# Performance work log

Measured on AMD Instinct MI355X. Metric: run time of the kernel, lower is better.

Reference implementation:

```python
import math
import jax
import jax.numpy as jnp
from jax import lax

D_MODEL = 2048
BATCH = 1
SEQ = 8192
DEPTH = 4
DEC_BATCH = 1
DEC_SEQ = 16384

N_EVEN = (DEPTH + 1) // 2
N_ODD = DEPTH // 2
EPS = 1e-6
Q_BLOCK = 128
GRID_W = 64
N_MEM = 256
D_FF = 5632

S5_WIDTH = D_MODEL // 2
S5_GROUP = 16
S5_GROUPS = S5_WIDTH // S5_GROUP
S5_STATE = 64
S5_DT_MIN = 1e-3
S5_DT_MAX = 1e-1
S5_LAMBDA_RE_MAX = -1e-4

DIFF_WIDTH = D_MODEL - S5_WIDTH
DIFF_HEAD = 64
DIFF_HEADS = DIFF_WIDTH // (2 * DIFF_HEAD)
DIFF_VHEAD = 2 * DIFF_HEAD
DIFF_SUBLN_EPS = 1e-5
EVEN_IN = S5_WIDTH + 3 * DIFF_WIDTH

GQA_HEAD = 128
GQA_HEADS = D_MODEL // GQA_HEAD
GQA_KV_HEADS = 4
GQA_GROUP = GQA_HEADS // GQA_KV_HEADS
ODD_IN = (GQA_HEADS + 2 * GQA_KV_HEADS) * GQA_HEAD
ROPE_AXIS = GQA_HEAD // 2
ROPE_THETA = 10000.0

X_HEADS = 4
X_HEAD = D_MODEL // X_HEADS


def rmsnorm(x, g, eps=EPS):
    xf = x.astype(jnp.float32)
    y = xf * lax.rsqrt(jnp.mean(xf * xf, axis=-1, keepdims=True) + eps)
    return (y * g.astype(jnp.float32)).astype(x.dtype)


def swiglu(h, w_gu, w_down):
    g, u = jnp.split(h @ w_gu, 2, axis=-1)
    return (jax.nn.silu(g) * u) @ w_down


def alibi_slopes(n):
    return jnp.asarray([2.0 ** (-8.0 * (i + 1) / n) for i in range(n)], dtype=jnp.float32)


def s5_combine(e1, e2):
    a1r, a1i, b1r, b1i = e1
    a2r, a2i, b2r, b2i = e2
    ar = a2r * a1r - a2i * a1i
    ai = a2r * a1i + a2i * a1r
    br = a2r * b1r - a2i * b1i + b2r
    bi = a2r * b1i + a2i * b1r + b2i
    return (ar, ai, br, bi)


def s5_mixer(u, lam_re, lam_im, log_dt, b_re, b_im, c_re, c_im, d_skip, glu_w, glu_b):
    bsz, L, _ = u.shape
    uf = u.astype(jnp.float32).reshape(bsz, L, S5_GROUPS, S5_GROUP)
    y = d_skip.astype(jnp.float32).reshape(S5_GROUPS, S5_GROUP) * uf
    for direction in range(2):
        lr = jnp.minimum(lam_re[direction].astype(jnp.float32), S5_LAMBDA_RE_MAX)
        li = lam_im[direction].astype(jnp.float32)
        dt = jnp.exp(log_dt[direction].astype(jnp.float32))[:, None]
        mag = jnp.exp(lr * dt)
        ab_re = mag * jnp.cos(li * dt)
        ab_im = mag * jnp.sin(li * dt)
        nr = ab_re - 1.0
        den = lr * lr + li * li
        f_re = ((nr * lr + ab_im * li) / den)[..., None]
        f_im = ((ab_im * lr - nr * li) / den)[..., None]
        br = b_re[direction].astype(jnp.float32)
        bi = b_im[direction].astype(jnp.float32)
        bb_re = f_re * br - f_im * bi
        bb_im = f_re * bi + f_im * br
        bu_re = jnp.einsum('blgh,gph->blgp', uf, bb_re)
        bu_im = jnp.einsum('blgh,gph->blgp', uf, bb_im)
        a_re = jnp.broadcast_to(ab_re, bu_re.shape)
        a_im = jnp.broadcast_to(ab_im, bu_im.shape)
        _, _, x_re, x_im = lax.associative_scan(
            s5_combine, (a_re, a_im, bu_re, bu_im), reverse=(direction == 1), axis=1)
        cr = c_re[direction].astype(jnp.float32)
        ci = c_im[direction].astype(jnp.float32)
        y = y + jnp.einsum('blgp,ghp->blgh', x_re, cr) - jnp.einsum('blgp,ghp->blgh', x_im, ci)
    y = y.reshape(bsz, L, S5_WIDTH).astype(u.dtype)
    g = jax.nn.gelu(y)
    return g * jax.nn.sigmoid(g @ glu_w + glu_b)


def diff_attention(q, k, v, lam, lambda_init, subln_g):
    bsz, H, _, L, d = q.shape
    nb = L // Q_BLOCK
    slopes = alibi_slopes(H)
    kpos = jnp.arange(L, dtype=jnp.int32)
    scale = d ** -0.5
    qb = q.reshape(bsz, H, 2, nb, Q_BLOCK, d).transpose(3, 0, 1, 2, 4, 5)
    starts = jnp.arange(nb, dtype=jnp.int32) * Q_BLOCK

    def block(args):
        qi, s0 = args
        qpos = s0 + jnp.arange(Q_BLOCK, dtype=jnp.int32)
        dist = jnp.abs(qpos[:, None] - kpos[None, :]).astype(jnp.float32)
        bias = -slopes[:, None, None] * dist
        s = jnp.einsum('bhmqd,bhmkd->bhmqk', qi, k,
                       preferred_element_type=jnp.float32) * scale + bias[None, :, None]
        p = jax.nn.softmax(s, axis=-1)
        a = p[:, :, 0] - lam * p[:, :, 1]
        return jnp.einsum('bhqk,bhke->bhqe', a.astype(v.dtype), v)

    o = lax.map(block, (qb, starts))
    o = o.transpose(1, 2, 0, 3, 4).reshape(bsz, H, L, 2 * d)
    return rmsnorm(o, subln_g, eps=DIFF_SUBLN_EPS) * (1.0 - lambda_init)


def even_mixer(h, w_in, w_out, lam_re, lam_im, log_dt, b_re, b_im, c_re, c_im, d_skip,
               glu_w, glu_b, lq1, lk1, lq2, lk2, subln_g, layer_idx):
    bsz, L, _ = h.shape
    z = h @ w_in
    u, q, k, v = jnp.split(z, [S5_WIDTH, S5_WIDTH + DIFF_WIDTH, S5_WIDTH + 2 * DIFF_WIDTH], axis=-1)
    ya = s5_mixer(u, lam_re, lam_im, log_dt, b_re, b_im, c_re, c_im, d_skip, glu_w, glu_b)
    q = q.reshape(bsz, L, DIFF_HEADS, 2, DIFF_HEAD).transpose(0, 2, 3, 1, 4)
    k = k.reshape(bsz, L, DIFF_HEADS, 2, DIFF_HEAD).transpose(0, 2, 3, 1, 4)
    v = v.reshape(bsz, L, DIFF_HEADS, DIFF_VHEAD).transpose(0, 2, 1, 3)
    lambda_init = 0.8 - 0.6 * math.exp(-0.3 * layer_idx)
    lam = (jnp.exp(jnp.sum(lq1.astype(jnp.float32) * lk1.astype(jnp.float32)))
           - jnp.exp(jnp.sum(lq2.astype(jnp.float32) * lk2.astype(jnp.float32))) + lambda_init)
    yb = diff_attention(q, k, v, lam, lambda_init, subln_g)
    yb = yb.transpose(0, 2, 1, 3).reshape(bsz, L, DIFF_WIDTH)
    return jnp.concatenate([ya, yb.astype(ya.dtype)], axis=-1) @ w_out


def axial_rope_tables(L):
    rows = L // GRID_W
    r = jnp.repeat(jnp.arange(rows, dtype=jnp.float32), GRID_W)
    c = jnp.tile(jnp.arange(GRID_W, dtype=jnp.float32), rows)
    inv = ROPE_THETA ** (-jnp.arange(0, ROPE_AXIS, 2, dtype=jnp.float32) / ROPE_AXIS)
    ang = jnp.stack([r[:, None] * inv, c[:, None] * inv], axis=1)
    return jnp.cos(ang), jnp.sin(ang)


def apply_axial_rope(x, cos, sin):
    xs = x.astype(jnp.float32).reshape(x.shape[:-1] + (2, 2, ROPE_AXIS // 2))
    x1 = xs[..., 0, :]
    x2 = xs[..., 1, :]
    o1 = x1 * cos - x2 * sin
    o2 = x2 * cos + x1 * sin
    return jnp.stack([o1, o2], axis=-2).reshape(x.shape).astype(x.dtype)


def gqa_attention(q, k, v):
    bsz, hk, g, L, d = q.shape
    nb = L // Q_BLOCK
    scale = d ** -0.5
    qb = q.reshape(bsz, hk, g, nb, Q_BLOCK, d).transpose(3, 0, 1, 2, 4, 5)

    def block(qi):
        s = jnp.einsum('bhgqd,bhkd->bhgqk', qi, k, preferred_element_type=jnp.float32) * scale
        p = jax.nn.softmax(s, axis=-1)
        return jnp.einsum('bhgqk,bhkd->bhgqd', p.astype(v.dtype), v)

    o = lax.map(block, qb)
    return o.transpose(1, 2, 3, 0, 4, 5).reshape(bsz, hk, g, L, d)


def odd_mixer(h, w_in, w_out, q_g, k_g, cos, sin):
    bsz, L, _ = h.shape
    z = h @ w_in
    q, k, v = jnp.split(z, [GQA_HEADS * GQA_HEAD, (GQA_HEADS + GQA_KV_HEADS) * GQA_HEAD], axis=-1)
    q = rmsnorm(q.reshape(bsz, L, GQA_HEADS, GQA_HEAD), q_g).transpose(0, 2, 1, 3)
    k = rmsnorm(k.reshape(bsz, L, GQA_KV_HEADS, GQA_HEAD), k_g).transpose(0, 2, 1, 3)
    v = v.reshape(bsz, L, GQA_KV_HEADS, GQA_HEAD).transpose(0, 2, 1, 3)
    q = apply_axial_rope(q, cos, sin).reshape(bsz, GQA_KV_HEADS, GQA_GROUP, L, GQA_HEAD)
    k = apply_axial_rope(k, cos, sin)
    o = gqa_attention(q, k, v)
    o = o.transpose(0, 3, 1, 2, 4).reshape(bsz, L, D_MODEL)
    return o @ w_out


def cross_attention(h, m, w_q, w_kv, w_o):
    bsz, L, _ = h.shape
    n = m.shape[1]
    q = (h @ w_q).reshape(bsz, L, X_HEADS, X_HEAD)
    k, v = jnp.split(m @ w_kv, 2, axis=-1)
    k = k.reshape(bsz, n, X_HEADS, X_HEAD)
    v = v.reshape(bsz, n, X_HEADS, X_HEAD)
    s = jnp.einsum('blhd,bnhd->bhln', q, k, preferred_element_type=jnp.float32) * (X_HEAD ** -0.5)
    p = jax.nn.softmax(s, axis=-1)
    o = jnp.einsum('bhln,bnhd->blhd', p.astype(v.dtype), v).reshape(bsz, L, D_MODEL)
    return o @ w_o


def encoder(x, mem, p):
    L = x.shape[1]
    cos, sin = axial_rope_tables(L)
    for l in range(DEPTH):
        x = x + 0.5 * swiglu(rmsnorm(x, p['ffn1_norm'][l]), p['ffn1_w_gu'][l], p['ffn1_w_down'][l])
        h = rmsnorm(x, p['mix_norm'][l])
        if l % 2 == 0:
            e = l // 2
            x = x + even_mixer(h, p['even_w_in'][e], p['even_w_out'][e],
                               p['s5_lambda_re'][e], p['s5_lambda_im'][e], p['s5_log_dt'][e],
                               p['s5_b_re'][e], p['s5_b_im'][e], p['s5_c_re'][e], p['s5_c_im'][e],
                               p['s5_d'][e], p['s5_glu_w'][e], p['s5_glu_b'][e],
                               p['diff_lambda_q1'][e], p['diff_lambda_k1'][e],
                               p['diff_lambda_q2'][e], p['diff_lambda_k2'][e],
                               p['diff_subln'][e], l)
        else:
            o = l // 2
            x = x + odd_mixer(h, p['odd_w_in'][o], p['odd_w_out'][o],
                              p['gqa_q_norm'][o], p['gqa_k_norm'][o], cos, sin)
        x = x + cross_attention(rmsnorm(x, p['cross_norm'][l]), rmsnorm(mem, p['mem_norm'][l]),
                                p['cross_w_q'][l], p['cross_w_kv'][l], p['cross_w_o'][l])
        x = x + 0.5 * swiglu(rmsnorm(x, p['ffn2_norm'][l]), p['ffn2_w_gu'][l], p['ffn2_w_down'][l])
    return rmsnorm(x, p['final_norm'])


def _dense(k, shape, fan_in):
    return jax.random.normal(k, shape, jnp.float32) * (fan_in ** -0.5)


# ... rest of the reference not shown
```

## Files before the change

kernel.hip:

```cpp
#include <hip/hip_runtime.h>
#include <cstdio>
#include <cstdint>

#define GAS __attribute__((address_space(1)))
#define LAS __attribute__((address_space(3)))
typedef unsigned short bf16_t;
typedef short bf16x8 __attribute__((ext_vector_type(8)));
typedef short s16x4 __attribute__((ext_vector_type(4)));
typedef float f32x2 __attribute__((ext_vector_type(2)));
typedef float f32x4 __attribute__((ext_vector_type(4)));
typedef float f32x8 __attribute__((ext_vector_type(8)));
typedef float f32x16 __attribute__((ext_vector_type(16)));
typedef unsigned u32x2 __attribute__((ext_vector_type(2)));
typedef unsigned u32x4 __attribute__((ext_vector_type(4)));
typedef GAS unsigned gu32;
#define RLX_AGENT __ATOMIC_RELAXED, __HIP_MEMORY_SCOPE_AGENT
#define LDS_WAIT() asm volatile("s_waitcnt lgkmcnt(0)" ::: "memory")
#define VM_WAIT() asm volatile("s_waitcnt vmcnt(0)" ::: "memory")
#define SBAR() __builtin_amdgcn_sched_barrier(0)

__device__ __forceinline__ unsigned cvt_pk_bf16(float lo, float hi) { unsigned r; asm volatile("v_cvt_pk_bf16_f32 %0, %1, %2" : "=v"(r) : "v"(lo), "v"(hi)); return r; }
__device__ __forceinline__ float bf2f(unsigned short b) { return __uint_as_float(((unsigned)b) << 16); }
__device__ __forceinline__ float bflo(unsigned w) { return __uint_as_float(w << 16); }
__device__ __forceinline__ float bfhi(unsigned w) { return __uint_as_float(w & 0xffff0000u); }
// ... 44 lines not shown
    }
    nloc = mine > 0u ? mine : 1u; nx = cnt > 0u ? cnt : 1u;
}
__device__ __forceinline__ void xcd_barrier(const XcdBarrier& b) {
    asm volatile("s_waitcnt vmcnt(0)" ::: "memory");
    __syncthreads();
    if (threadIdx.x == 0) {
        unsigned* bar = b.bar;
        __builtin_amdgcn_s_waitcnt(0);
        unsigned nloc = b.st[0], nx = b.st[1];
        if (nloc == 0u) { xcd_barrier_complete(bar, b.x, nloc, nx); b.st[0] = nloc; b.st[1] = nx; }
        const unsigned old = xb_add(&bar[XB_XSUB(b.x)], 1u);
        const unsigned gen = old / nloc;
        if (old + 1u == (gen + 1u) * nloc) {
            __builtin_amdgcn_fence(__ATOMIC_RELEASE, "agent");
            asm volatile("s_waitcnt vmcnt(0)" ::: "memory");
            const unsigned og = xb_add(&bar[XB_TOP], 1u);
            const unsigned tg = og / nx;
            if (og + 1u == (tg + 1u) * nx) xb_add(&bar[XB_TOPGEN], 1u);
            else XB_SPIN(xb_ld(&bar[XB_TOPGEN]) == tg, bar);
            __builtin_amdgcn_fence(__ATOMIC_ACQUIRE, "agent");
            xb_add(&bar[XB_XGEN(b.x)], 1u);
            asm volatile("s_waitcnt vmcnt(0)" ::: "memory");
        } else {
            XB_SPIN(xb_ld(&bar[XB_XGEN(b.x)]) == gen, bar);
            __builtin_amdgcn_fence(__ATOMIC_ACQUIRE, "agent");
            asm volatile("s_waitcnt vmcnt(0)" ::: "memory");
        }
    }
    __syncthreads();
}

namespace pg8 {
constexpr int BM = 256, BK = 64, HALF = 128, HTB = HALF * BK * 2, STAGE_BYTES = 8 * HTB, NXCD = 8, WGM = 8;
__host__ __device__ __forceinline__ int lds_byte(int r, int c) { const int st = (r >> 4) * 2 + (c >> 5), rr = r & 15, cc = c & 31, ob = rr * 64 + cc * 2; return st * 1024 + (ob ^ (((ob >> 9) & 1) << 5)); }
__host__ __device__ __forceinline__ void stage_rc(int b, int& R, int& C) { const int st = b / 1024, sb = b % 1024, swz = sb ^ (((sb >> 9) & 1) << 5); R = (st >> 1) * 16 + swz / 64; C = (st & 1) * 32 + (swz % 64) / 2; }
__host__ __device__ __forceinline__ int perm32(int rho) { const int n = rho >> 4, i = rho & 15; return 8 * (i >> 2) + 4 * n + (i & 3); }

struct Unit { int pm, pn, z; };
struct Enum {
    int nM, nN, nZ, nwg, G, c, rev;
    __device__ __forceinline__ void init(int nM_, int nN_, int nZ_, int G_, int c_) { nM = nM_; nN = nN_; nZ = nZ_; nwg = nM * nN * nZ; G = G_; c = c_; rev = 0; }
    __device__ __forceinline__ bool next(int i, Unit& u) const {
        const long L = (long)i * G + c; if (L >= nwg) return false;
        int wgid = (int)L; { const int q = nwg / NXCD, r = nwg % NXCD, xcd = wgid % NXCD, off = wgid / NXCD; wgid = (xcd < r ? xcd * (q + 1) : r * (q + 1) + (xcd - r) * q) + off; }
        const int per = nM * nN; u.z = wgid / per; wgid -= u.z * per;
        const int nig = WGM * nN, gid = wgid / nig, fm = gid * WGM, gsz = (nM - fm) < WGM ? (nM - fm) : WGM;
        u.pm = fm + ((wgid % nig) % gsz); u.pn = (wgid % nig) / gsz; if (rev) u.pm = nM - 1 - u.pm; return true;
    }
};

template <class Epi, class Sched>
__device__ __forceinline__ void gemm_phase(LAS unsigned char* lds, const int lda, const int ldb, const int K, const Sched& S, const Epi& E, const int tid) {
    const int wid = __builtin_amdgcn_readfirstlane(tid >> 6), lane = tid & 63, wr = wid >> 2, wc = wid & 3, fr = lane & 15, fq = lane >> 4;
    const int nt = K / BK;
    unsigned voffA[2], voffB[2];
#pragma unroll
    for (int i = 0; i < 2; ++i) { int R, C; stage_rc(tid * 16 + i * 8192, R, C); const int Rb = Epi::PERM ? ((R & ~31) + perm32(R & 31)) : R;
        voffA[i] = (unsigned)(R * lda + C) * 2u; voffB[i] = (unsigned)(Rb * ldb + C) * 2u; }
    const size_t kstep = (size_t)(BK * 2);
    const size_t hstepA = (size_t)HALF * lda * 2, hstepB = (size_t)HALF * ldb * 2;
    const unsigned ldsw = (unsigned)wid * 1024u;
    const int aoff = lds_byte(wr * 64 + fr, fq * 8), boff = lds_byte(wc * 32 + fr, fq * 8);
#define PG8_SA(b, h) (((b) * 2 + (h)) * HTB)
#define PG8_SB(b, h) ((4 + (b) * 2 + (h)) * HTB)
#define PG8_STAGE(bufoff, gbase, voff) do { _Pragma("unroll") for (int _i = 0; _i < 2; ++_i) \
        __builtin_amdgcn_global_load_lds((const unsigned*)((const char*)(gbase) + (voff)[_i]), (LAS unsigned*)(lds + (bufoff) + ldsw + _i * 8192), 16, 0, 0); } while (0)
#define PG8_LDA(dst, b, h) do { _Pragma("unroll") for (int m = 0; m < 4; ++m) _Pragma("unroll") for (int k = 0; k < 2; ++k) dst[m][k] = *(const LAS bf16x8*)(lds + PG8_SA(b, h) + aoff + m * 2048 + k * 1024); } while (0)
#define PG8_LDB(dst, b, h) do { _Pragma("unroll") for (int n = 0; n < 2; ++n) _Pragma("unroll") for (int k = 0; k < 2; ++k) dst[n][k] = *(const LAS bf16x8*)(lds + PG8_SB(b, h) + boff + n * 2048 + k * 1024); } while (0)
#define PG8_MMA(ai, bj, At, Bt) do { __builtin_amdgcn_s_setprio(1); _Pragma("unroll") for (int m = 0; m < 4; ++m) _Pragma("unroll") for (int n = 0; n < 2; ++n) _Pragma("unroll") for (int k = 0; k < 2; ++k) \
        acc[ai][bj][m][n] = __builtin_amdgcn_mfma_f32_16x16x32_bf16(Bt[n][k], At[m][k], acc[ai][bj][m][n], 0, 0, 0); __builtin_amdgcn_s_setprio(0); } while (0)
#define PG8_WAIT_V(n) asm volatile("s_waitcnt vmcnt(" #n ")" ::: "memory")
#define PG8_WAIT_L(n) asm volatile("s_waitcnt lgkmcnt(" #n ")" ::: "memory")
#define PG8_BAR __builtin_amdgcn_s_barrier()
#define PG8_SCHED __builtin_amdgcn_sched_barrier(0)
    Unit cur, nxt; int ui = 0;
    if (!S.next(0, cur)) return;
    f32x4 acc[2][2][4][2];
#pragma unroll
    for (int a = 0; a < 2; ++a)
// ... 547 lines not shown
    LAS float* scr = (LAS float*)(F.lds + F.wave * 16384);
    const int gw = F.bid * NWAVES + F.wave, NGW = F.G * NWAVES;
    constexpr int IT_GU = (DM / 64) * (2 * DFF / 32), IT_D = (DFF / 64) * (DM / 32), IT_WINE = (DM / 64) * (EVEN_IN / 32), IT_SQ = (DM / 64) * (DM / 32), IT_GLU = (S5W / 64) * (S5W / 32),
                  IT_WINO = (DM / 64) * (ODD_IN / 32), IT_KV = (DM / 64) * (2 * DM / 32);
    constexpr int N_GU = 8 * IT_GU, N_D = 8 * IT_D, N_WINE = 2 * IT_WINE, N_WOUTE = 2 * IT_SQ, N_GLU = 2 * IT_GLU, N_WINO = 2 * IT_WINO, N_WOUTO = 2 * IT_SQ, N_KV = 4 * IT_KV, N_WO = 4 * IT_SQ;
    constexpr int NITEMS = N_GU + N_D + N_WINE + N_WOUTE + N_GLU + N_WINO + N_WOUTO + N_KV + N_WO;
    for (int it = gw; it < NITEMS; it += NGW) {
        int r = it;
        if (r < N_GU) { const int w = r / IT_GU, l = w >> 1, f = w & 1; transpose_item<1>(F.in[f ? I_F2GU : I_F1GU] + (size_t)l * DM * 2 * DFF, DM, 2 * DFF, (bf16_t*)WSP(WS_WGU + w * SZ_WGU), scr, r % IT_GU, F.lane, F.in[f ? I_F2N : I_F1N] + l * DM); continue; } r -= N_GU;
        if (r < N_D) { const int w = r / IT_D, l = w >> 1, f = w & 1; transpose_item<0>(F.in[f ? I_F2D : I_F1D] + (size_t)l * DFF * DM, DFF, DM, (bf16_t*)WSP(WS_WD + w * SZ_WD), scr, r % IT_D, F.lane); continue; } r -= N_D;
        if (r < N_WINE) { const int e = r / IT_WINE; transpose_item<0>(F.in[I_EWIN] + (size_t)e * DM * EVEN_IN, DM, EVEN_IN, (bf16_t*)WSP(WS_WINE + e * SZ_WINE), scr, r % IT_WINE, F.lane, F.in[I_MIXN] + (2 * e) * DM); continue; } r -= N_WINE;
        if (r < N_WOUTE) { const int e = r / IT_SQ; transpose_item<0>(F.in[I_EWOUT] + (size_t)e * DM * DM, DM, DM, (bf16_t*)WSP(WS_WOUTE + e * SZ_SQ), scr, r % IT_SQ, F.lane); continue; } r -= N_WOUTE;
        if (r < N_GLU) { const int e = r / IT_GLU; transpose_item<0>(F.in[I_GLUW] + (size_t)e * S5W * S5W, S5W, S5W, (bf16_t*)WSP(WS_GLU + e * SZ_GLU), scr, r % IT_GLU, F.lane); continue; } r -= N_GLU;
        if (r < N_WINO) { const int o = r / IT_WINO; transpose_item<0>(F.in[I_OWIN] + (size_t)o * DM * ODD_IN, DM, ODD_IN, (bf16_t*)WSP(WS_WINO + o * SZ_WINO), scr, r % IT_WINO, F.lane, F.in[I_MIXN] + (2 * o + 1) * DM); continue; } r -= N_WINO;
        if (r < N_WOUTO) { const int o = r / IT_SQ; transpose_item<0>(F.in[I_OWOUT] + (size_t)o * DM * DM, DM, DM, (bf16_t*)WSP(WS_WOUTO + o * SZ_SQ), scr, r % IT_SQ, F.lane); continue; } r -= N_WOUTO;
        if (r < N_KV) { const int l = r / IT_KV; transpose_item<0>(F.in[I_CWKV] + (size_t)l * DM * 2 * DM, DM, 2 * DM, (bf16_t*)POOLP(PL_WKVT) + (size_t)l * 2 * DM * DM, scr, r % IT_KV, F.lane); continue; } r -= N_KV;
        { const int l = r / IT_SQ; transpose_item<0>(F.in[I_CWO] + (size_t)l * DM * DM, DM, DM, (bf16_t*)POOLP(PL_WOT) + (size_t)l * DM * DM, scr, r % IT_SQ, F.lane); }
    }
    convert_rows(F.in[I_CWQ], (bf16_t*)POOLP(PL_WQB), (size_t)4 * DM * DM / 8, (size_t)F.bid * NTHREADS + F.tid, (size_t)F.G * NTHREADS);
    for (int m = gw; m < 4 * 2 * NMEM; m += NGW) { const int l = m / (2 * NMEM), s = (m / NMEM) & 1, j = m % NMEM;
        rms_row_to_bf16(F.in[s ? I_MS : I_MP] + (size_t)j * DM, F.in[I_MN] + l * DM, (bf16_t*)POOLP(PL_MEMN) + (size_t)m * DM, nullptr, F.lane); }
    for (int m = gw; m < TT; m += NGW) { const float* src = m < T_P ? F.in[I_XP] + (size_t)m * DM : F.in[I_XS] + (size_t)(m - T_P) * DM;
        const f32x4* xr = (const f32x4*)src + F.lane; u32x2* bo = (u32x2*)((bf16_t*)WSP(WS_HB) + (size_t)m * DM) + F.lane; float s = 0.f;
        const int rr = m & 255, ai = rr >> 7, wr = (rr >> 6) & 1, mm = (rr >> 4) & 3, fr = rr & 15, cc = 4 * F.lane, bj = cc >> 7, wc = (cc >> 5) & 3, fq = (cc >> 3) & 3, n = (cc >> 2) & 1;
        unsigned* xl = (unsigned*)(WSP(WS_X) + (size_t)(m >> 8) * 8 * 65536) + ((size_t)((ai * 4 + mm) * 512 + (wr * 4 + wc) * 64 + fq * 16 + fr)) * 4 + bj * 2 + n;
#pragma unroll
        for (int j = 0; j < 8; ++j) { const f32x4 v = xr[64 * j]; unsigned a0, a1, lo; res_enc4(v, a0, a1, lo); bo[64 * j] = (u32x2){a0, a1}; xl[(size_t)j * 16384] = lo; s += (v.x * v.x + v.y * v.y) + (v.z * v.z + v.w * v.w); }
        s = wave_sum(s);
        if (F.lane < 8) ((float*)(WSP(WS_MISC) + MISC_PSS))[(size_t)m * 8 + F.lane] = F.lane == 0 ? s : 0.f; }
    { float* rope = (float*)(WSP(WS_MISC) + MISC_ROPE); const int gt = F.bid * NTHREADS + F.tid;
      if (gt < 256 * 32) { const int pos = gt >> 5, i = gt & 31; const float inv = powf(10000.0f, -(float)(2 * i) / 64.0f); float sn, cs; sincosf((float)pos * inv, &sn, &cs); rope[gt * 2] = cs; rope[gt * 2 + 1] = sn; }
      if (gt < 2) { float s1 = 0.f, s2 = 0.f; for (int q = 0; q < 64; ++q) { s1 += F.in[I_LQ1][gt * 64 + q] * F.in[I_LK1][gt * 64 + q]; s2 += F.in[I_LQ2][gt * 64 + q] * F.in[I_LK2][gt * 64 + q]; }
          const float linit = 0.8f - 0.6f * expf(-0.3f * (float)(2 * gt)); ((float*)(WSP(WS_MISC) + MISC_LAM))[gt * 2] = expf(s1) - expf(s2) + linit; ((float*)(WSP(WS_MISC) + MISC_LAM))[gt * 2 + 1] = linit; } }
    __syncthreads();
    for (int w = F.bid; w < 2 * S5G; w += F.G) s5_precompute_group(F, w / S5G, w % S5G);
}

#ifndef GQA_SDEPTH
#define GQA_SDEPTH 1
#endif
#ifndef DIFF_SDEPTH
#define DIFF_SDEPTH 1
#endif
#ifndef ATT_SETPRIO
#define ATT_SETPRIO 0
#endif
#if ATT_SETPRIO
#define ATT_PRIO(x) __builtin_amdgcn_s_setprio(x)
#else
#define ATT_PRIO(x) do {} while (0)
#endif
namespace att {
constexpr int NW = 8, QBLK = 32, KVBLK = 64, DV = 128;
constexpr float THR = 8.f;
__device__ __forceinline__ int crow(int r, int hi) { return (r & 3) + 8 * (r >> 2) + 4 * hi; }
template <int DQK> __device__ __forceinline__ int kswz(int row, int colB) { if (DQK == 128) return row * 256 + (colB ^ ((row & 7) << 4)); else return row * 128 + (colB ^ (((row >> 1) & 7) << 4)); }
__device__ __forceinline__ int v_st(int k, int c) { const int kk = (k & ~0xC) | ((k & 4) << 1) | ((k & 8) >> 1); return ((kk >> 3) * 4 + (c >> 5)) * 512 + ((kk & 7) * 32 + (c & 31)) * 2; }
__device__ __forceinline__ int v_rd_base(int lane) { return ((lane & 3) << 3) | (((lane >> 2) & 3) << 6) | (((lane >> 4) & 1) << 5) | (((lane >> 5) & 1) << 8); }
constexpr int v_rd_off(int d0, int ks, int half) { return d0 * 512 + ks * 4096 + half * 2048; }
template <int OFF> __device__ __forceinline__ s16x4 tr_read(int vb) { s16x4 r; asm volatile("ds_read_b64_tr_b16 %0, %1 offset:%2" : "=&v"(r) : "v"(vb), "i"(OFF) : "memory"); return r; }
template <int D0> __device__ __forceinline__ void pv_one(f32x16& od, int vb, bf16x8 pa0, bf16x8 pa1, bf16x8 pa2, bf16x8 pa3) {
  const s16x4 l0 = tr_read<v_rd_off(D0, 0, 0)>(vb), h0 = tr_read<v_rd_off(D0, 0, 1)>(vb), l1 = tr_read<v_rd_off(D0, 1, 0)>(vb), h1 = tr_read<v_rd_off(D0, 1, 1)>(vb);
  const s16x4 l2 = tr_read<v_rd_off(D0, 2, 0)>(vb), h2 = tr_read<v_rd_off(D0, 2, 1)>(vb), l3 = tr_read<v_rd_off(D0, 3, 0)>(vb), h3 = tr_read<v_rd_off(D0, 3, 1)>(vb);
  asm volatile("s_waitcnt lgkmcnt(0)" ::: "memory"); SBAR();
#define PK(L, H) (bf16x8){L[0], L[1], L[2], L[3], H[0], H[1], H[2], H[3]}
  ATT_PRIO(1);
  od = __builtin_amdgcn_mfma_f32_32x32x16_bf16(pa0, PK(l0, h0), od, 0, 0, 0);
  od = __builtin_amdgcn_mfma_f32_32x32x16_bf16(pa1, PK(l1, h1), od, 0, 0, 0);
// ... 90 lines not shown
  qkt<DQK, ALIBI>(pA0, pA1, K_lds, qr, r32, hi, qpos, sl); partialSM<DQK>(pA0, pA1, m_reg, mnA, alA);
  SLOAD(SO, KVBLK); if (SDEPTH == 2) { if (2 < NT) SLOAD(SE, 2 * KVBLK); }
  SWAIT(); SWRITE(1, SO); __syncthreads();
  _Pragma("unroll 1") for (int j = 1; j + 1 < NT; j += 2) {
    SBAR(); qkt<DQK, ALIBI>(pB0, pB1, K_lds + SHM_K, qr, r32, hi, qpos - (float)(j * KVBLK), sl);
    finishSM(pA0, pA1, alA, l_reg, pa0, pa1, pa2, pa3); SBAR();
    SLOAD(SO, (j + SDEPTH) * KVBLK); SBAR();
    pv_d0(o, vb0, pa0, pa1, pa2, pa3); partialSM<DQK>(pB0, pB1, m_reg, mnB, alB);
    __syncthreads(); SWAIT(); SWRITE(0, SE);
    RESC(alB); __syncthreads();
    SBAR(); qkt<DQK, ALIBI>(pA0, pA1, K_lds, qr, r32, hi, qpos - (float)((j + 1) * KVBLK), sl);
    finishSM(pB0, pB1, alB, l_reg, pa0, pa1, pa2, pa3); SBAR();
    if (SDEPTH == 1 || j + 3 < NT) SLOAD(SE, (j + 1 + SDEPTH) * KVBLK); SBAR();
    pv_d0(o, vb0 + SHM_V, pa0, pa1, pa2, pa3); partialSM<DQK>(pA0, pA1, m_reg, mnA, alA);
    __syncthreads(); SWAIT(); SWRITE(1, SO);
    RESC(alA); __syncthreads();
  }
  SBAR(); qkt<DQK, ALIBI>(pB0, pB1, K_lds + SHM_K, qr, r32, hi, qpos - (float)((NT - 1) * KVBLK), sl);
  finishSM(pA0, pA1, alA, l_reg, pa0, pa1, pa2, pa3); SBAR();
  pv_d0(o, vb0, pa0, pa1, pa2, pa3); partialSM<DQK>(pB0, pB1, m_reg, mnB, alB);
  __syncthreads(); RESC(alB);
  finishSM(pB0, pB1, alB, l_reg, pa0, pa1, pa2, pa3); SBAR();
  pv_d0(o, vb0 + SHM_V, pa0, pa1, pa2, pa3);
  if (hi == 0) li_l[r32] = l_reg; asm volatile("s_waitcnt lgkmcnt(0)" ::: "memory");
#pragma unroll
  for (int r = 0; r < 16; ++r) { const float rl = __builtin_amdgcn_rcpf(li_l[crow(r, hi)]);
#pragma unroll
    for (int d0 = 0; d0 < 4; ++d0) o[d0][r] *= rl; }
#undef SLOAD
#undef SWRITE
#undef SWAIT
#undef RESC
}
}

__device__ __forceinline__ void gqa_attn_phase(const Frame& F) {
    const bf16_t* Z = (const bf16_t*)POOLP(PL_Z); bf16_t* CAT = (bf16_t*)POOLP(PL_CAT);
    constexpr int NU_S = 16 * (T_S / 256), NU = NU_S + 16 * (T_P / 256);
    for (int L = F.bid; L < NU; L += F.G) {
        int tid = threadIdx.x; asm volatile("" : "+v"(tid));
        const int lane = tid & 63, r32 = lane & 31, hi = lane >> 5, wid = tid >> 6;
        int seq, head, qb;
        if (L < NU_S) { const int x = L & 7, r = L >> 3, kvh = x & 3, half = x >> 2; seq = 1; head = kvh * 4 + (r & 3); qb = half * 32 + (r >> 2); }
        else { const int Lp = L - NU_S, x = Lp & 7, r = Lp >> 3, kvh = x & 3, half = x >> 2; seq = 0; head = kvh * 4 + (r & 3); qb = half * 16 + (r >> 2); }
        const int t0 = seq ? T_P : 0, slen = seq ? T_S : T_P, kvh = head >> 2;
        const bf16_t* Qw = Z + (size_t)(t0 + qb * 256 + wid * 32 + r32) * ZLD + head * 128 + hi * 8;
        const bf16_t* Kh = Z + (size_t)t0 * ZLD + 2048 + kvh * 128; const bf16_t* Vh = Z + (size_t)t0 * ZLD + 2560 + kvh * 128;
        f32x16 o[4];
        att::attn_pass<128, false, GQA_SDEPTH, ZLD>(Qw, Kh, Vh, slen, F.ldsg, o, 0.f, 0.f, tid);
        bf16_t* Ow = CAT + (size_t)(t0 + qb * 256 + wid * 32) * DM + head * 128;
#pragma unroll
        for (int r = 0; r < 16; ++r) { const int orow = att::crow(r, hi);
#pragma unroll
            for (int d0 = 0; d0 < 4; ++d0) Ow[(size_t)orow * DM + d0 * 32 + r32] = f2bf(o[d0][r]); }
    }
}

__device__ __forceinline__ void qk_bound_pass(const Frame& F, int e) {
    const bf16_t* Z = (const bf16_t*)POOLP(PL_Z); unsigned* ctl = (unsigned*)WSP(WS_CTL) + CW_QKB + e * 64;
    const int gw = F.bid * NWAVES + F.wave, NGW = F.G * NWAVES, lane = F.lane;
    float mx[2][2] = {{0.f, 0.f}, {0.f, 0.f}};
    for (int t = gw; t < TT; t += NGW) {
        const bf16_t* row = Z + (size_t)t * ZLD + lane * 16;
#pragma unroll
        for (int qk = 0; qk < 2; ++qk) { const u32x4 a = *(const u32x4*)(row + qk * 1024), b = *(const u32x4*)(row + qk * 1024 + 8);
            float s = bflo(a.x) * bflo(a.x) + bfhi(a.x) * bfhi(a.x) + bflo(a.y) * bflo(a.y) + bfhi(a.y) * bfhi(a.y) + bflo(a.z) * bflo(a.z) + bfhi(a.z) * bfhi(a.z) + bflo(a.w) * bflo(a.w) + bfhi(a.w) * bfhi(a.w)
// ... 59 lines not shown
        float ss[16];
#pragma unroll
        for (int r = 0; r < 16; ++r) ss[r] = 0.f;
#pragma unroll
        for (int d0 = 0; d0 < 4; ++d0) {
#pragma unroll
            for (int q = 0; q < 4; ++q) { const f32x4 s4 = st[d0 * 4 + q];
#pragma unroll
                for (int i = 0; i < 4; ++i) { const int r = 4 * q + i; const float a = s4[i] - lam * o[d0][r]; o[d0][r] = a; ss[r] += a * a; } }
            asm volatile("" ::: "memory"); }
#pragma unroll
        for (int r = 0; r < 16; ++r) { float s = ss[r]; s += __shfl_xor(s, 1); s += __shfl_xor(s, 2); s += __shfl_xor(s, 4); s += __shfl_xor(s, 8); s += __shfl_xor(s, 16);
            ss[r] = (1.0f - linit) / sqrtf(s * (1.f / 128.f) + SUBLN_EPS); }
        bf16_t* Ow = CAT + (size_t)(t0 + qb * 256 + wid * 32) * DM + 1024 + head * 128;
#pragma unroll
        for (int d0 = 0; d0 < 4; ++d0) { const float gcol = sg[d0 * 32 + r32];
#pragma unroll
            for (int r = 0; r < 16; ++r) Ow[(size_t)att::crow(r, hi) * DM + d0 * 32 + r32] = f2bf(o[d0][r] * ss[r] * gcol); }
    }
}

constexpr int PH_BASE = 3, PH_PER = 16, PH_END = PH_BASE + 8 * PH_PER - 1;
__host__ __device__ inline bool phase_exists(int pid) {
    if (pid < PH_BASE) return true;
    const int hl = (pid - PH_BASE) / PH_PER, k = (pid - PH_BASE) % PH_PER, f = hl & 1, l = hl >> 1;
    if (k <= 1) return true;
    if (k == 14) return hl == 7;
    if (k == 15 || f == 1 || k == 2 || k == 10 || k == 12) return false;
    if ((l & 1) && (k == 6 || k == 7 || k == 8)) return false;
    return true;
}

__device__ __forceinline__ bool fresh_frame(Frame& F) { int t = threadIdx.x; asm volatile("" : "+v"(t)); F.tid = t; F.lane = t & 63; F.wave = __builtin_amdgcn_readfirstlane(t >> 6); return true; }
__global__ void __launch_bounds__(NTHREADS, 2) fwd_kernel(Args args) {
    extern __shared__ __attribute__((aligned(16))) unsigned char lds[];
    Frame F;
    F.lds = (LAS unsigned char*)lds; F.ldsg = (char*)lds;
    F.MISC = (volatile LAS unsigned*)(F.lds + MISC_OFF);
    F.tid = threadIdx.x; F.lane = F.tid & 63; F.wave = __builtin_amdgcn_readfirstlane(F.tid >> 6);
    F.G = gridDim.x; F.bid = blockIdx.x; F.in = args.in; F.x = args.out; F.ws = args.ws;
    for (int u = F.tid; u < (LDS_BYTES - RING_BYTES) / 4; u += NTHREADS) ((LAS unsigned*)(F.lds + RING_BYTES))[u] = 0u;
    __syncthreads();
    XcdBarrier bar = xcd_barrier_post((unsigned*)(F.ws + WS_CTL) + CW_BAR + args.li * XCD_BAR_WORDS, F.MISC + 8);
    const int lo = args.ph_lo, hi = args.ph_hi;
#define PH(p) (lo <= (p) && (p) < hi && fresh_frame(F))
#define ENDPH(p) do { if ((p) + 1 < hi) xcd_barrier(bar); } while (0)
    float* const PSS = (float*)(F.ws + WS_MISC + MISC_PSS);
    const int rep = args.pad;
#ifdef PROBE_K
#define RSCALE(s) (rep == 0 ? (s) : 0.0f)
#else
#define RSCALE(s) (s)
#endif

    if (PH(0)) { prologue_phase(F); ENDPH(0); }
    if (PH(1)) {
        auto S = make_sched(F, POOLP(PL_MEMN), DM, POOLP(PL_WKVT), DM, 256, 2 * DM, 8, ZKv{});
        EpiBf16<0> E{(bf16_t*)POOLP(PL_KVB), 2 * DM, (size_t)256 * 2 * DM, 0, 0, nullptr, nullptr, nullptr};
        pg8::gemm_phase(F.lds, DM, DM, DM, S, E, F.tid); ENDPH(1);
    }
    if (PH(2)) {
        { auto S = make_sched(F, POOLP(PL_KVB), 2 * DM, POOLP(PL_WQB), DM, 256, DM, 32, ZKf{});
          EpiBf16<2> E{(bf16_t*)WSP(WS_KF), DM, (size_t)256 * DM, 0, 0, F.in[I_CN], nullptr, nullptr};
          pg8::gemm_phase(F.lds, 2 * DM, DM, 512, S, E, F.tid); }
        { auto S = make_sched(F, POOLP(PL_WOT), DM, POOLP(PL_KVB), 2 * DM, DM, 256, 32, ZVw{});
          EpiBf16<0> E{(bf16_t*)WSP(WS_VWT), 1024, (size_t)DM * 1024, 256, 2, nullptr, nullptr, nullptr};
          pg8::gemm_phase(F.lds, DM, 2 * DM, 512, S, E, F.tid); }
        ENDPH(2);
    }
    for (int hl = 0; hl < 8; ++hl) {
        const int l = hl >> 1, f = hl & 1, pb = PH_BASE + hl * PH_PER, eo = l >> 1;
        const bool even = (l & 1) == 0;
        if (PH(pb + 0)) {
            auto S = make_sched(F, WSP(WS_HB), DM, WSP(WS_WGU + (size_t)hl * SZ_WGU), DM, TT, 2 * DFF, 1, ZNone{});
            EpiSwiglu E{F.ws, DFF, F.lds};
            pg8::gemm_phase(F.lds, DM, DM, DM, S, E, F.tid);
            ENDPH(pb + 0);
        }
        if (PH(pb + 1)) {
            auto S = make_sched(F, POOLP(PL_ACT), DFF, WSP(WS_WD + (size_t)hl * SZ_WD), DFF, TT, DM, 1, ZNone{});
            { EpiResidNorm E{RSCALE(0.5f), F.ws, (LAS float*)(F.lds + EXCH_OFF)}; pg8::gemm_phase(F.lds, DFF, DFF, DFF, S, E, F.tid); }
            ENDPH(pb + 1);
        }
        if (f == 0) {
            if (even) {
                if (PH(pb + 3)) {
                    auto S = make_sched(F, WSP(WS_HB), DM, WSP(WS_WINE + (size_t)eo * SZ_WINE), DM, TT, EVEN_IN, 1, ZNone{});
                    EpiWinEven E{F.ws, F.lds};
                    pg8::gemm_phase(F.lds, DM, DM, DM, S, E, F.tid);
                    ENDPH(pb + 3);
                }
                if (PH(pb + 4)) {
                    auto S = make_sched(F, POOLP(PL_UX), S5K2, WSP(WS_WST + (size_t)eo * 64 * SZ_WST), S5K1, NCH, S5NS, S5G, ZLin{(size_t)NCH * S5K2 * 2, SZ_WST});
                    EpiF32 E{(float*)POOLP(PL_SST), S5G * S5NS, (size_t)S5NS};
                    pg8::gemm_phase(F.lds, S5K2, S5K1, S5K1, S, E, F.tid);
                    qk_bound_pass(F, eo); ENDPH(pb + 4);
                }
                if (PH(pb + 5)) { s5_scan_phase(F, eo); ENDPH(pb + 5); }
                if (PH(pb + 6)) {
                    auto S = make_sched(F, POOLP(PL_UX), S5K2, WSP(WS_TG + (size_t)eo * 64 * SZ_TG), S5K2, NCH, S5K1, S5G, ZLin{(size_t)NCH * S5K2 * 2, SZ_TG});
                    EpiS5Out E{(bf16_t*)POOLP(PL_GB)};
                    pg8::gemm_phase(F.lds, S5K2, S5K2, S5K2, S, E, F.tid); ENDPH(pb + 6);
                }
                if (PH(pb + 7)) {
                    auto S = make_sched(F, POOLP(PL_GB), S5W, WSP(WS_GLU + (size_t)eo * SZ_GLU), S5W, TT, S5W, 1, ZNone{});
                    EpiGlu E{(const bf16_t*)POOLP(PL_GB), F.in[I_GLUB] + eo * S5W, (bf16_t*)POOLP(PL_CAT)};
                    pg8::gemm_phase(F.lds, S5W, S5W, S5W, S, E, F.tid); ENDPH(pb + 7);
                }
                if (PH(pb + 8)) { diff_attn_phase(F, eo, rep); ENDPH(pb + 8); }
            } else {
                if (PH(pb + 3)) {
                    auto S = make_sched(F, WSP(WS_HB), DM, WSP(WS_WINO + (size_t)eo * SZ_WINO), DM, TT, ODD_IN, 1, ZNone{});
                    EpiBf16<1> E{(bf16_t*)POOLP(PL_Z), ZLD, 0, 0, 0, nullptr, F.ws, F.lds};
                    pg8::gemm_phase(F.lds, DM, DM, DM, S, E, F.tid); ENDPH(pb + 3);
                }
                if (PH(pb + 4)) { qk_prep_phase(F, eo); ENDPH(pb + 4); }
                if (PH(pb + 5)) { gqa_attn_phase(F); ENDPH(pb + 5); }
            }
            if (PH(pb + 9)) {
                auto S = make_sched(F, POOLP(PL_CAT), DM, even ? WSP(WS_WOUTE + (size_t)eo * SZ_SQ) : WSP(WS_WOUTO + (size_t)eo * SZ_SQ), DM, TT, DM, 1, ZNone{});
                { EpiResidNorm E{RSCALE(1.0f), F.ws, (LAS float*)(F.lds + EXCH_OFF)}; pg8::gemm_phase(F.lds, DM, DM, DM, S, E, F.tid); }
                ENDPH(pb + 9);
            }
            if (PH(pb + 11)) {
                auto S = make_sched(F, WSP(WS_HB), DM, WSP(WS_KF + (size_t)l * 2 * SZ_KF), DM, TT, 1024, 1, ZNone{}); S.split = T_P / 256; S.bseq = SZ_KF;
                EpiCrossSm E{F.ws, (LAS f32x2*)(F.lds + EXCH_OFF), F.lds};
                pg8::gemm_phase(F.lds, DM, DM, DM, S, E, F.tid);
                ENDPH(pb + 11);
            }
            if (PH(pb + 13)) {
                auto S = make_sched(F, POOLP(PL_CP), 1024, WSP(WS_VWT + (size_t)l * 2 * SZ_KF), 1024, TT, DM, 1, ZNone{}); S.split = T_P / 256; S.bseq = SZ_KF;
                EpiResidNorm E{RSCALE(1.0f), F.ws, (LAS float*)(F.lds + EXCH_OFF)};
                pg8::gemm_phase(F.lds, 1024, 1024, 1024, S, E, F.tid); ENDPH(pb + 13);
            }
        }
        if (hl == 7 && PH(pb + 14)) { final_norm_phase(F, F.in[I_FINN]); ENDPH(pb + 14); }
    }
#undef PH
#undef ENDPH
}

#ifndef MK_PER_PHASE
#define MK_PER_PHASE 0
#endif
extern "C" void kernel_launch(void* const* d_in, const int* in_sizes, int n_in, void* d_out, int out_size, void* d_ws, size_t ws_size, hipStream_t stream) {
    static int grid = 0;
    if (grid == 0) {
        if (n_in != N_IN || out_size != TT * DM || ws_size < WS_END) { fprintf(stderr, "kernel_launch: unexpected shapes: n_in %d out %d ws %zu (need %zu)\n", n_in, out_size, ws_size, (size_t)WS_END); grid = -1; return; }
        int dev = 0, cus = 0, per_cu = 0;
        if (hipGetDevice(&dev) != hipSuccess || hipDeviceGetAttribute(&cus, hipDeviceAttributeMultiprocessorCount, dev) != hipSuccess) { grid = -1; return; }
        if (hipFuncSetAttribute((const void*)fwd_kernel, hipFuncAttributeMaxDynamicSharedMemorySize, LDS_BYTES) != hipSuccess) { fprintf(stderr, "kernel_launch: hipFuncSetAttribute failed\n"); grid = -1; return; }
        if (hipOccupancyMaxActiveBlocksPerMultiprocessor(&per_cu, (const void*)fwd_kernel, NTHREADS, LDS_BYTES) != hipSuccess || per_cu < 1) { fprintf(stderr, "kernel_launch: occupancy query says %d\n", per_cu); (void)hipGetLastError(); grid = -1; return; }
        grid = cus;
    }
    if (grid < 0) return;
    (void)hipMemsetAsync((char*)d_ws + WS_CTL, 0, CTL_BYTES, stream);
    Args a{};
    for (int i = 0; i < N_IN; ++i) a.in[i] = (const float*)d_in[i];
    a.out = (float*)d_out; a.ws = (unsigned char*)d_ws; a.pad = 0;
#if MK_PER_PHASE
    int li = 0;
    for (int p = 0; p < PH_END; ++p) { if (!phase_exists(p)) continue; a.ph_lo = p; a.ph_hi = p + 1; a.li = li++; a.pad = 0;
        hipLaunchKernelGGL(fwd_kernel, dim3(grid), dim3(NTHREADS), LDS_BYTES, stream, a);
#ifdef PROBE_K
        { const int kind = p < PH_BASE ? 100 + p : (p - PH_BASE) % PH_PER;
          if (kind == PROBE_K) for (int r = 1; r <= PROBE_REPS; ++r) { a.pad = r; hipLaunchKernelGGL(fwd_kernel, dim3(grid), dim3(NTHREADS), LDS_BYTES, stream, a); } }
// ... 10 lines not shown
```

Baseline: 22.73 ms.

## Shrink GEMM tile-group width, overlap S5 precompute, drop a grid barrier

Lowers the GEMM workgroup M-grouping width from 8 to 4 and makes it a per-schedule field, so the SwiGLU gate/up GEMM can use its own value. Moves the S5 per-group precompute out of the setup phase into the tail of the memory KV GEMM phase, with blocks assigned in reverse so idle blocks pick it up. Removes the grid-wide barrier between the GLU GEMM phase and the differential-attention phase when both run in the same launch. Also adds an unused three-stage attention pass template. The barrier removal relies on diff attention not reading GLU output produced by other blocks, and the new grouping changes L2 reuse of the tiles.

```diff
diff --git a/kernel.hip b/kernel.hip
--- a/kernel.hip
+++ b/kernel.hip
@@ -100,20 +100,20 @@
 }
 
 namespace pg8 {
-constexpr int BM = 256, BK = 64, HALF = 128, HTB = HALF * BK * 2, STAGE_BYTES = 8 * HTB, NXCD = 8, WGM = 8;
+constexpr int BM = 256, BK = 64, HALF = 128, HTB = HALF * BK * 2, STAGE_BYTES = 8 * HTB, NXCD = 8, WGM = 4;
 __host__ __device__ __forceinline__ int lds_byte(int r, int c) { const int st = (r >> 4) * 2 + (c >> 5), rr = r & 15, cc = c & 31, ob = rr * 64 + cc * 2; return st * 1024 + (ob ^ (((ob >> 9) & 1) << 5)); }
 __host__ __device__ __forceinline__ void stage_rc(int b, int& R, int& C) { const int st = b / 1024, sb = b % 1024, swz = sb ^ (((sb >> 9) & 1) << 5); R = (st >> 1) * 16 + swz / 64; C = (st & 1) * 32 + (swz % 64) / 2; }
 __host__ __device__ __forceinline__ int perm32(int rho) { const int n = rho >> 4, i = rho & 15; return 8 * (i >> 2) + 4 * n + (i & 3); }
 
 struct Unit { int pm, pn, z; };
 struct Enum {
-    int nM, nN, nZ, nwg, G, c, rev;
-    __device__ __forceinline__ void init(int nM_, int nN_, int nZ_, int G_, int c_) { nM = nM_; nN = nN_; nZ = nZ_; nwg = nM * nN * nZ; G = G_; c = c_; rev = 0; }
+    int nM, nN, nZ, nwg, G, c, rev, wgm;
+    __device__ __forceinline__ void init(int nM_, int nN_, int nZ_, int G_, int c_) { nM = nM_; nN = nN_; nZ = nZ_; nwg = nM * nN * nZ; G = G_; c = c_; rev = 0; wgm = WGM; }
     __device__ __forceinline__ bool next(int i, Unit& u) const {
         const long L = (long)i * G + c; if (L >= nwg) return false;
         int wgid = (int)L; { const int q = nwg / NXCD, r = nwg % NXCD, xcd = wgid % NXCD, off = wgid / NXCD; wgid = (xcd < r ? xcd * (q + 1) : r * (q + 1) + (xcd - r) * q) + off; }
         const int per = nM * nN; u.z = wgid / per; wgid -= u.z * per;
-        const int nig = WGM * nN, gid = wgid / nig, fm = gid * WGM, gsz = (nM - fm) < WGM ? (nM - fm) : WGM;
+        const int nig = wgm * nN, gid = wgid / nig, fm = gid * wgm, gsz = (nM - fm) < wgm ? (nM - fm) : wgm;
         u.pm = fm + ((wgid % nig) % gsz); u.pn = (wgid % nig) / gsz; if (rev) u.pm = nM - 1 - u.pm; return true;
     }
 };
@@ -727,8 +727,9 @@
       if (gt < 256 * 32) { const int pos = gt >> 5, i = gt & 31; const float inv = powf(10000.0f, -(float)(2 * i) / 64.0f); float sn, cs; sincosf((float)pos * inv, &sn, &cs); rope[gt * 2] = cs; rope[gt * 2 + 1] = sn; }
       if (gt < 2) { float s1 = 0.f, s2 = 0.f; for (int q = 0; q < 64; ++q) { s1 += F.in[I_LQ1][gt * 64 + q] * F.in[I_LK1][gt * 64 + q]; s2 += F.in[I_LQ2][gt * 64 + q] * F.in[I_LK2][gt * 64 + q]; }
           const float linit = 0.8f - 0.6f * expf(-0.3f * (float)(2 * gt)); ((float*)(WSP(WS_MISC) + MISC_LAM))[gt * 2] = expf(s1) - expf(s2) + linit; ((float*)(WSP(WS_MISC) + MISC_LAM))[gt * 2 + 1] = linit; } }
-    __syncthreads();
-    for (int w = F.bid; w < 2 * S5G; w += F.G) s5_precompute_group(F, w / S5G, w % S5G);
+}
+__device__ __forceinline__ void s5_precompute_phase(const Frame& F) {
+    for (int w = F.G - 1 - F.bid; w < 2 * S5G; w += F.G) s5_precompute_group(F, w / S5G, w % S5G);
 }
 
 #ifndef GQA_SDEPTH
@@ -885,6 +886,60 @@
 #undef SWAIT
 #undef RESC
 }
+template <int DQK, bool ALIBI, int LDKV>
+__device__ __forceinline__ void attn_pass3(const bf16_t* __restrict__ Qw, const bf16_t* __restrict__ Kh, const bf16_t* __restrict__ Vh, int seq, char* lds, f32x16 (&o)[4], float qpos, float sl, int tid) {
+  constexpr int SHM_V = KVBLK * DV * 2, SHM_K = KVBLK * DQK * 2;
+  const int wid = tid >> 6, lane = tid & 63, r32 = lane & 31, hi = lane >> 5;
+  char* V_lds = lds; char* K_lds = lds + 3 * SHM_V;
+  float* ws = (float*)(lds + 3 * SHM_V + 3 * SHM_K) + wid * 64; float* li_l = ws; float* al_l = ws + 32;
+  float m_reg = -1e30f, l_reg = 0; bf16x8 qr[DQK / 16];
+#pragma unroll
+  for (int d0 = 0; d0 < 4; ++d0) o[d0] = f32x16{};
+#pragma unroll
+  for (int d0 = 0; d0 < DQK / 16; ++d0) qr[d0] = *reinterpret_cast<const bf16x8*>(Qw + d0 * 16);
+  const int sr = tid >> 4, sc = (tid & 15) * 8, vst0 = v_st(sr, sc), vst1 = v_st(32 + sr, sc);
+  const int kr = DQK == 128 ? sr : (tid >> 3), kc = DQK == 128 ? sc : (tid & 7) * 8;
+  const int vb0 = (int)(uintptr_t)V_lds + v_rd_base(lane);
+  bf16x8 vs0, vs1, ks0, ks1;
+#define SLOAD(k0) do { vs0 = *(const bf16x8*)(Vh + (size_t)((k0) + sr) * LDKV + sc); vs1 = *(const bf16x8*)(Vh + (size_t)((k0) + 32 + sr) * LDKV + sc); \
+    ks0 = *(const bf16x8*)(Kh + (size_t)((k0) + kr) * LDKV + kc); if (DQK == 128) ks1 = *(const bf16x8*)(Kh + (size_t)((k0) + 32 + kr) * LDKV + kc); } while (0)
+#define SWRITE(b) do { *(bf16x8*)(V_lds + (b) * SHM_V + vst0) = vs0; *(bf16x8*)(V_lds + (b) * SHM_V + vst1) = vs1; \
+    *(bf16x8*)(K_lds + (b) * SHM_K + kswz<DQK>(kr, kc * 2)) = ks0; if (DQK == 128) *(bf16x8*)(K_lds + (b) * SHM_K + kswz<DQK>(32 + kr, kc * 2)) = ks1; } while (0)
+#define RESC(a) do { if (__any((a) < 1.f)) { if (hi == 0) al_l[r32] = (a); asm volatile("s_waitcnt lgkmcnt(0)" ::: "memory"); \
+    _Pragma("unroll") for (int d = 0; d < 4; ++d) _Pragma("unroll") for (int r = 0; r < 16; ++r) o[d][r] *= al_l[crow(r, hi)]; } } while (0)
+  f32x16 pA0, pA1, pB0, pB1; float mnA, mnB, alA, alB; bf16x8 pa0, pa1, pa2, pa3; const int NT = seq / KVBLK;
+  __syncthreads();
+  SLOAD(0); asm volatile("s_waitcnt vmcnt(0)" ::: "memory"); SWRITE(0);
+  SLOAD(KVBLK); asm volatile("s_waitcnt vmcnt(0)" ::: "memory"); SWRITE(1);
+  if (2 < NT) SLOAD(2 * KVBLK);
+  __syncthreads();
+  qkt<DQK, ALIBI>(pA0, pA1, K_lds, qr, r32, hi, qpos, sl); partialSM<DQK>(pA0, pA1, m_reg, mnA, alA);
+  int s0 = 0, s1 = 1, s2 = 2;
+#define ITER(PC0, PC1, mnC, alC, PP0, PP1, alP, t, DO_WRITE, DO_LOAD) do { \
+    if (DO_WRITE) { asm volatile("s_waitcnt vmcnt(0)" ::: "memory"); SWRITE(s2); } \
+    SBAR(); qkt<DQK, ALIBI>(PC0, PC1, K_lds + s1 * SHM_K, qr, r32, hi, qpos - (float)((t) * KVBLK), sl); \
+    finishSM(PP0, PP1, alP, l_reg, pa0, pa1, pa2, pa3); SBAR(); \
+    if (DO_LOAD) SLOAD(((t) + 2) * KVBLK); SBAR(); \
+    pv_d0(o, vb0 + s0 * SHM_V, pa0, pa1, pa2, pa3); partialSM<DQK>(PC0, PC1, m_reg, mnC, alC); \
+    RESC(alC); __syncthreads(); \
+    { const int t_ = s0; s0 = s1; s1 = s2; s2 = t_; } } while (0)
+  _Pragma("unroll 1") for (int t = 1; t + 2 < NT; t += 2) {
+    ITER(pB0, pB1, mnB, alB, pA0, pA1, alA, t, true, true);
+    ITER(pA0, pA1, mnA, alA, pB0, pB1, alB, t + 1, true, (t + 3 < NT));
+  }
+  ITER(pB0, pB1, mnB, alB, pA0, pA1, alA, NT - 1, false, false);
+  finishSM(pB0, pB1, alB, l_reg, pa0, pa1, pa2, pa3); SBAR();
+  pv_d0(o, vb0 + s0 * SHM_V, pa0, pa1, pa2, pa3);
+  if (hi == 0) li_l[r32] = l_reg; asm volatile("s_waitcnt lgkmcnt(0)" ::: "memory");
+#pragma unroll
+  for (int r = 0; r < 16; ++r) { const float rl = __builtin_amdgcn_rcpf(li_l[crow(r, hi)]);
+#pragma unroll
+    for (int d0 = 0; d0 < 4; ++d0) o[d0][r] *= rl; }
+#undef ITER
+#undef SLOAD
+#undef SWRITE
+#undef RESC
+}
 }
 
 __device__ __forceinline__ void gqa_attn_phase(const Frame& F) {
@@ -1010,6 +1065,9 @@
 }
 
 __device__ __forceinline__ bool fresh_frame(Frame& F) { int t = threadIdx.x; asm volatile("" : "+v"(t)); F.tid = t; F.lane = t & 63; F.wave = __builtin_amdgcn_readfirstlane(t >> 6); return true; }
+#ifndef GU_WGM
+#define GU_WGM 4
+#endif
 __global__ void __launch_bounds__(NTHREADS, 2) fwd_kernel(Args args) {
     extern __shared__ __attribute__((aligned(16))) unsigned char lds[];
     Frame F;
@@ -1035,7 +1093,8 @@
     if (PH(1)) {
         auto S = make_sched(F, POOLP(PL_MEMN), DM, POOLP(PL_WKVT), DM, 256, 2 * DM, 8, ZKv{});
         EpiBf16<0> E{(bf16_t*)POOLP(PL_KVB), 2 * DM, (size_t)256 * 2 * DM, 0, 0, nullptr, nullptr, nullptr};
-        pg8::gemm_phase(F.lds, DM, DM, DM, S, E, F.tid); ENDPH(1);
+        pg8::gemm_phase(F.lds, DM, DM, DM, S, E, F.tid);
+        s5_precompute_phase(F); ENDPH(1);
     }
     if (PH(2)) {
         { auto S = make_sched(F, POOLP(PL_KVB), 2 * DM, POOLP(PL_WQB), DM, 256, DM, 32, ZKf{});
@@ -1050,7 +1109,7 @@
         const int l = hl >> 1, f = hl & 1, pb = PH_BASE + hl * PH_PER, eo = l >> 1;
         const bool even = (l & 1) == 0;
         if (PH(pb + 0)) {
-            auto S = make_sched(F, WSP(WS_HB), DM, WSP(WS_WGU + (size_t)hl * SZ_WGU), DM, TT, 2 * DFF, 1, ZNone{});
+            auto S = make_sched(F, WSP(WS_HB), DM, WSP(WS_WGU + (size_t)hl * SZ_WGU), DM, TT, 2 * DFF, 1, ZNone{}); S.wgm = GU_WGM;
             EpiSwiglu E{F.ws, DFF, F.lds};
             pg8::gemm_phase(F.lds, DM, DM, DM, S, E, F.tid);
             ENDPH(pb + 0);
@@ -1083,7 +1142,8 @@
                 if (PH(pb + 7)) {
                     auto S = make_sched(F, POOLP(PL_GB), S5W, WSP(WS_GLU + (size_t)eo * SZ_GLU), S5W, TT, S5W, 1, ZNone{});
                     EpiGlu E{(const bf16_t*)POOLP(PL_GB), F.in[I_GLUB] + eo * S5W, (bf16_t*)POOLP(PL_CAT)};
-                    pg8::gemm_phase(F.lds, S5W, S5W, S5W, S, E, F.tid); ENDPH(pb + 7);
+                    pg8::gemm_phase(F.lds, S5W, S5W, S5W, S, E, F.tid);
+                    if (!PH(pb + 8)) ENDPH(pb + 7);
                 }
                 if (PH(pb + 8)) { diff_attn_phase(F, eo, rep); ENDPH(pb + 8); }
             } else {
@@ -1097,7 +1157,7 @@
             }
             if (PH(pb + 9)) {
                 auto S = make_sched(F, POOLP(PL_CAT), DM, even ? WSP(WS_WOUTE + (size_t)eo * SZ_SQ) : WSP(WS_WOUTO + (size_t)eo * SZ_SQ), DM, TT, DM, 1, ZNone{});
-                { EpiResidNorm E{RSCALE(1.0f), F.ws, (LAS float*)(F.lds + EXCH_OFF)}; pg8::gemm_phase(F.lds, DM, DM, DM, S, E, F.tid); }
+                    { EpiResidNorm E{RSCALE(1.0f), F.ws, (LAS float*)(F.lds + EXCH_OFF)}; pg8::gemm_phase(F.lds, DM, DM, DM, S, E, F.tid); }
                 ENDPH(pb + 9);
             }
             if (PH(pb + 11)) {
@@ -1109,7 +1169,7 @@
             if (PH(pb + 13)) {
                 auto S = make_sched(F, POOLP(PL_CP), 1024, WSP(WS_VWT + (size_t)l * 2 * SZ_KF), 1024, TT, DM, 1, ZNone{}); S.split = T_P / 256; S.bseq = SZ_KF;
                 EpiResidNorm E{RSCALE(1.0f), F.ws, (LAS float*)(F.lds + EXCH_OFF)};
-                pg8::gemm_phase(F.lds, 1024, 1024, 1024, S, E, F.tid); ENDPH(pb + 13);
+                    pg8::gemm_phase(F.lds, 1024, 1024, 1024, S, E, F.tid); ENDPH(pb + 13);
             }
         }
         if (hl == 7 && PH(pb + 14)) { final_norm_phase(F, F.in[I_FINN]); ENDPH(pb + 14); }
```

Measured after the change: 22.61 ms. No clear change (-0.6%).
